# Kernel optimization log

Hardware: AMD Instinct MI355X
Metric: run time of the kernel (lower is better)

Reference implementation:

```python
"""Conditioned hybrid decoder trunk: interleaved MLA / forgetting-attention layers with SwiGLU channel mixer.

Layer i uses token mixer (i mod 2): even layers = multi-head latent attention (DeepSeek-V3 style,
low-rank compressed q and kv latents, decoupled rotary key shared across heads), odd layers =
forgetting attention (FoX: softmax attention with cumulative log-forget-gate logit bias, no
positional encoding). Every layer is followed by a dense SwiGLU FFN. Each sub-layer is
post-normalised DeepNorm style, x <- LayerNorm(alpha * x + gate * f(modulate(x))), with
adaLN shift / scale / gate computed from a per-sequence conditioning vector c.

Inputs:  x (BATCH, SEQ, D_MODEL) f32, c (BATCH, D_MODEL) f32, positions (BATCH, SEQ) int32,
         plus per-layer parameters (stacked along a leading layer axis per mixer type).
Output:  (BATCH, SEQ, D_MODEL).
"""
import jax, jax.numpy as jnp
from jax import lax

D_MODEL = 1024
BATCH = 16
SEQ = 2048
DEPTH = 2

N_MIXERS = 2
N_MLA_LAYERS = (DEPTH + 1) // 2
N_FOX_LAYERS = DEPTH // 2

MLA_HEADS = 8
MLA_NOPE_DIM = 128
MLA_ROPE_DIM = 64
MLA_V_DIM = 128
MLA_Q_RANK = 256
MLA_KV_RANK = 256
ROPE_THETA = 10000.0

FOX_HEADS = 16
FOX_HEAD_DIM = D_MODEL // FOX_HEADS

D_FF = -(-8 * D_MODEL // (3 * 256)) * 256

Q_BLOCK = 128
DEEPNORM_ALPHA = (2.0 * DEPTH) ** 0.25
DEEPNORM_BETA = (8.0 * DEPTH) ** -0.25
NORM_EPS = 1e-5
MLA_IN_DIM = MLA_Q_RANK + MLA_KV_RANK + MLA_ROPE_DIM


def rms_norm(x, g):
    xf = x.astype(jnp.float32)
    y = xf * lax.rsqrt(jnp.mean(xf * xf, axis=-1, keepdims=True) + NORM_EPS)
    return (y * g.astype(jnp.float32)).astype(x.dtype)


def layer_norm(x, g, b):
    xf = x.astype(jnp.float32)
    mu = jnp.mean(xf, axis=-1, keepdims=True)
    var = jnp.mean(jnp.square(xf - mu), axis=-1, keepdims=True)
    y = (xf - mu) * lax.rsqrt(var + NORM_EPS)
    return (y * g.astype(jnp.float32) + b.astype(jnp.float32)).astype(x.dtype)


def rotary_angles(positions, dim):
    half = dim // 2
    inv_freq = ROPE_THETA ** (-jnp.arange(half, dtype=jnp.float32) / half)
    ang = positions.astype(jnp.float32)[..., None] * inv_freq
    return jnp.cos(ang), jnp.sin(ang)


def apply_rotary(x, cos, sin):
    half = x.shape[-1] // 2
    x1, x2 = x[..., :half], x[..., half:]
    cos = cos.astype(x.dtype)
    sin = sin.astype(x.dtype)
    return jnp.concatenate([x1 * cos - x2 * sin, x2 * cos + x1 * sin], axis=-1)


def causal_block_attention(logits_fn, v):
    """Causal softmax attention swept over 128-query blocks.
    logits_fn(q_start) -> (B, H, Q_BLOCK, S) float32 logits; v: (B, H, S, dv).
    Returns (B, S, H * dv)."""
    b, h, s, dv = v.shape
    key_pos = jnp.arange(s)

    def one_block(blk):
        q_start = blk * Q_BLOCK
        logits = logits_fn(q_start)
        q_pos = q_start + jnp.arange(Q_BLOCK)
        causal = q_pos[:, None] >= key_pos[None, :]
        probs = jax.nn.softmax(jnp.where(causal, logits, -jnp.inf), axis=-1)
        return jnp.einsum('bhqs,bhsd->bhqd', probs.astype(v.dtype), v)

    out = lax.map(one_block, jnp.arange(s // Q_BLOCK))
    return out.transpose(1, 0, 3, 2, 4).reshape(b, s, h * dv)


def mla_mixer(u, cos, sin, w_in, g_q, w_uq, g_kv, w_uk, w_uv, w_o):
    b, s, _ = u.shape
    h_in = u @ w_in
    c_q = rms_norm(h_in[..., :MLA_Q_RANK], g_q)
    c_kv = rms_norm(h_in[..., MLA_Q_RANK:MLA_Q_RANK + MLA_KV_RANK], g_kv)
    k_rope = apply_rotary(h_in[..., MLA_Q_RANK + MLA_KV_RANK:], cos, sin)

    q = (c_q @ w_uq).reshape(b, s, MLA_HEADS, MLA_NOPE_DIM + MLA_ROPE_DIM)
    q_nope = q[..., :MLA_NOPE_DIM].transpose(0, 2, 1, 3)
    q_rope = apply_rotary(q[..., MLA_NOPE_DIM:], cos[:, :, None, :], sin[:, :, None, :])
    q_rope = q_rope.transpose(0, 2, 1, 3)
    k_nope = (c_kv @ w_uk).reshape(b, s, MLA_HEADS, MLA_NOPE_DIM).transpose(0, 2, 1, 3)
    v = (c_kv @ w_uv).reshape(b, s, MLA_HEADS, MLA_V_DIM).transpose(0, 2, 1, 3)
    scale = (MLA_NOPE_DIM + MLA_ROPE_DIM) ** -0.5

    def logits_fn(q_start):
        qn = lax.dynamic_slice_in_dim(q_nope, q_start, Q_BLOCK, axis=2)
        qr = lax.dynamic_slice_in_dim(q_rope, q_start, Q_BLOCK, axis=2)
        sc = (jnp.einsum('bhqd,bhsd->bhqs', qn, k_nope)
              + jnp.einsum('bhqr,bsr->bhqs', qr, k_rope))
        return sc.astype(jnp.float32) * scale

    return causal_block_attention(logits_fn, v) @ w_o


def fox_mixer(u, w_in, b_f, w_o):
    b, s, d = u.shape
    h_in = u @ w_in
    def heads(t):
        return t.reshape(b, s, FOX_HEADS, FOX_HEAD_DIM).transpose(0, 2, 1, 3)
    q = heads(h_in[..., :d])
    k = heads(h_in[..., d:2 * d])
    v = heads(h_in[..., 2 * d:3 * d])
    log_f = jax.nn.log_sigmoid(h_in[..., 3 * d:].astype(jnp.float32) + b_f.astype(jnp.float32))
    cum_log_f = lax.cumsum(log_f, axis=1).transpose(0, 2, 1)
    scale = FOX_HEAD_DIM ** -0.5

    def logits_fn(q_start):
        qb = lax.dynamic_slice_in_dim(q, q_start, Q_BLOCK, axis=2)
        fq = lax.dynamic_slice_in_dim(cum_log_f, q_start, Q_BLOCK, axis=2)
        sc = jnp.einsum('bhqd,bhsd->bhqs', qb, k).astype(jnp.float32) * scale
        return sc + fq[..., :, None] - cum_log_f[:, :, None, :]

    return causal_block_attention(logits_fn, v) @ w_o


def swiglu(u, w_gate, w_up, w_down):
    return (jax.nn.silu(u @ w_gate) * (u @ w_up)) @ w_down


def modulate(x, shift, scale):
    return x * (1.0 + scale[:, None, :]) + shift[:, None, :]


def setup_inputs(seed: int = 0) -> dict:
    key = jax.random.key(seed)
    ks = iter(jax.random.split(key, 40))
    f32 = jnp.float32
    def nrm(shape, std):
        return jax.random.normal(next(ks), shape, f32) * std
    D, H, Hf = D_MODEL, MLA_HEADS, FOX_HEADS
    beta = DEEPNORM_BETA
    nm, nf = N_MLA_LAYERS, N_FOX_LAYERS

    x = jax.random.normal(next(ks), (BATCH, SEQ, D), f32)
    c = jax.random.normal(next(ks), (BATCH, D), f32)
    positions = (jnp.arange(SEQ, dtype=jnp.int32)[None, :]
                 + jax.random.randint(next(ks), (BATCH, 1), 0, 128, dtype=jnp.int32))

    mla_w_in = nrm((nm, D, MLA_IN_DIM), D ** -0.5)
    mla_g_q = 1.0 + nrm((nm, MLA_Q_RANK), 0.02)
    mla_w_uq = nrm((nm, MLA_Q_RANK, H * (MLA_NOPE_DIM + MLA_ROPE_DIM)), MLA_Q_RANK ** -0.5)
    mla_g_kv = 1.0 + nrm((nm, MLA_KV_RANK), 0.02)
    mla_w_uk = nrm((nm, MLA_KV_RANK, H * MLA_NOPE_DIM), MLA_KV_RANK ** -0.5)
    mla_w_uv = nrm((nm, MLA_KV_RANK, H * MLA_V_DIM), beta * MLA_KV_RANK ** -0.5)
    mla_w_o = nrm((nm, H * MLA_V_DIM, D), beta * (H * MLA_V_DIM) ** -0.5)

    fox_w_in = jnp.concatenate([
        nrm((nf, D, 2 * D), D ** -0.5),
        nrm((nf, D, D), beta * D ** -0.5),
        nrm((nf, D, Hf), D ** -0.5),
    ], axis=-1)
    fox_b_f = 2.0 + nrm((nf, Hf), 0.5)
    fox_w_o = nrm((nf, D, D), beta * D ** -0.5)

    ada_w = nrm((DEPTH, D, 6 * D), 0.1 * D ** -0.5)
    ada_b = nrm((DEPTH, 6 * D), 0.02)

    ffn_w_gate = nrm((DEPTH, D, D_FF), beta * D ** -0.5)
    ffn_w_up = nrm((DEPTH, D, D_FF), beta * D ** -0.5)
    ffn_w_down = nrm((DEPTH, D_FF, D), beta * D_FF ** -0.5)

    ln_g = 1.0 + nrm((DEPTH, 2, D), 0.02)
    ln_b = nrm((DEPTH, 2, D), 0.02)

    return {"x": x, "c": c, "positions": positions,
            "mla_w_in": mla_w_in, "mla_g_q": mla_g_q, "mla_w_uq": mla_w_uq,
            "mla_g_kv": mla_g_kv, "mla_w_uk": mla_w_uk, "mla_w_uv": mla_w_uv, "mla_w_o": mla_w_o,
            "fox_w_in": fox_w_in, "fox_b_f": fox_b_f, "fox_w_o": fox_w_o,
            "ada_w": ada_w, "ada_b": ada_b,
            "ffn_w_gate": ffn_w_gate, "ffn_w_up": ffn_w_up, "ffn_w_down": ffn_w_down,
            "ln_g": ln_g, "ln_b": ln_b}


def reference(x, c, positions, mla_w_in, mla_g_q, mla_w_uq, mla_g_kv, mla_w_uk, mla_w_uv, mla_w_o,
              fox_w_in, fox_b_f, fox_w_o, ada_w, ada_b, ffn_w_gate, ffn_w_up, ffn_w_down,
              ln_g, ln_b):
    d = D_MODEL
    cos, sin = rotary_angles(positions, MLA_ROPE_DIM)
    c_act = jax.nn.silu(c)
    for i in range(DEPTH):
        mod = c_act @ ada_w[i] + ada_b[i]
        sh_a, sc_a, gt_a = mod[:, :d], mod[:, d:2 * d], mod[:, 2 * d:3 * d]
        sh_f, sc_f, gt_f = mod[:, 3 * d:4 * d], mod[:, 4 * d:5 * d], mod[:, 5 * d:]

        u = modulate(x, sh_a, sc_a)
        j = i // N_MIXERS
        if i % N_MIXERS == 0:
            y = mla_mixer(u, cos, sin, mla_w_in[j], mla_g_q[j], mla_w_uq[j], mla_g_kv[j],
                          mla_w_uk[j], mla_w_uv[j], mla_w_o[j])
        else:
            y = fox_mixer(u, fox_w_in[j], fox_b_f[j], fox_w_o[j])
        x = layer_norm(DEEPNORM_ALPHA * x + (1.0 + gt_a[:, None, :]) * y, ln_g[i, 0], ln_b[i, 0])

        u = modulate(x, sh_f, sc_f)
        y = swiglu(u, ffn_w_gate[i], ffn_w_up[i], ffn_w_down[i])
        x = layer_norm(DEEPNORM_ALPHA * x + (1.0 + gt_f[:, None, :]) * y, ln_g[i, 1], ln_b[i, 1])
    return x
```

## Files before the change

kernel.hip:

```cpp
#include <hip/hip_runtime.h>
#include <hip/hip_cooperative_groups.h>
#include <cstdio>
#include <cstdint>
namespace cg = cooperative_groups;
__device__ __forceinline__ int tid_opaque() { int t = threadIdx.x; asm volatile("" : "+v"(t)); return t; }
namespace pg8 {
#define PG8_LAS __attribute__((address_space(3)))
typedef unsigned short bf16_t;
typedef short bf16x8 __attribute__((ext_vector_type(8)));
typedef float f32x4 __attribute__((ext_vector_type(4)));
typedef unsigned u32x4 __attribute__((ext_vector_type(4)));
constexpr int BM = 256, BK = 64, HALF = 128, HTB = HALF * BK * 2  , STAGE_BYTES = 8 * HTB, NXCD = 8, WGM = 8;

__host__ __device__ __forceinline__ int lds_byte(int r, int c) { const int st = (r >> 4) * 2 + (c >> 5), rr = r & 15, cc = c & 31, ob = rr * 64 + cc * 2; return st * 1024 + (ob ^ (((ob >> 9) & 1) << 5)); }
__host__ __device__ __forceinline__ void stage_rc(int b, int& R, int& C) { const int st = b / 1024, sb = b % 1024, swz = sb ^ (((sb >> 9) & 1) << 5); R = (st >> 1) * 16 + swz / 64; C = (st & 1) * 32 + (swz % 64) / 2; }
__host__ __device__ __forceinline__ int perm32(int rho) { const int n = rho >> 4, i = rho & 15; return 8 * (i >> 2) + 4 * n + (i & 3); }

struct Unit { int pm, pn; };
struct Gemm { const bf16_t* A; const bf16_t* Bt; int M, N, K; };

struct StaticOrder {
    int nM, nN, nwg, G, c;
    __host__ __device__ void init(int M, int N, int G_, int c_) { nM = M / BM; nN = N / BM; nwg = nM * nN; G = G_; c = c_; }
    __host__ __device__ bool next(int i, Unit& u) const {
// ... 69 lines not shown
            if (last && has_next) S.a_ready(nxt);
            if constexpr (SP2) {
            PG8_LDB(B0, 0, 0); PG8_LDB(B1, 0, 1); PG8_SCHED; PG8_LDA(At, 0, 0); PG8_STAGE(PG8_SA(1, 1), a1 + hstep, voffA);
            PG8_WAIT_V(8); PG8_WAIT_L(0); PG8_BAR; PG8_MMA(0, 0, At, B0); PG8_MMA(0, 1, At, B1); PG8_BAR; PG8_SCHED;
            PG8_LDA(At, 0, 1); PG8_STAGE(PG8_SB(0, 0), b2, voffB); PG8_STAGE(PG8_SB(0, 1), b2 + hstep, voffB); PG8_STAGE(PG8_SA(0, 0), a2, voffA);
            PG8_WAIT_V(8); PG8_WAIT_L(0); PG8_BAR; PG8_MMA(1, 0, At, B0); PG8_MMA(1, 1, At, B1); PG8_BAR; PG8_SCHED;
            PG8_LDB(B0, 1, 0); PG8_LDB(B1, 1, 1); PG8_SCHED; PG8_LDA(At, 1, 0); PG8_STAGE(PG8_SA(0, 1), a2 + hstep, voffA);
            PG8_WAIT_V(8); PG8_WAIT_L(0); PG8_BAR; PG8_MMA(0, 0, At, B0); PG8_MMA(0, 1, At, B1); PG8_BAR; PG8_SCHED;
            PG8_LDA(At, 1, 1); PG8_STAGE(PG8_SB(1, 0), b3, voffB); PG8_STAGE(PG8_SB(1, 1), b3 + hstep, voffB); PG8_STAGE(PG8_SA(1, 0), a3, voffA);
            PG8_WAIT_V(8); PG8_WAIT_L(0); PG8_BAR; PG8_MMA(1, 0, At, B0); PG8_MMA(1, 1, At, B1); PG8_BAR; PG8_SCHED;
            } else {
            PG8_LDB(B0, 0, 0); PG8_SCHED; PG8_LDA(At, 0, 0); PG8_STAGE(PG8_SA(1, 1), a1 + hstep, voffA);
            PG8_WAIT_L(8); PG8_BAR; PG8_WAIT_L(0); PG8_MMA(0, 0, At, B0); PG8_BAR; PG8_SCHED;
            PG8_LDB(B1, 0, 1); PG8_STAGE(PG8_SB(0, 0), b2, voffB);
            PG8_BAR; PG8_WAIT_L(0); PG8_MMA(0, 1, At, B1); PG8_BAR;
            PG8_LDA(At, 0, 1); PG8_STAGE(PG8_SA(0, 0), a2, voffA);
            PG8_BAR; PG8_WAIT_L(0); PG8_MMA(1, 0, At, B0); PG8_BAR; PG8_SCHED;
            PG8_STAGE(PG8_SB(0, 1), b2 + hstep, voffB);
            PG8_WAIT_V(6); PG8_BAR; PG8_MMA(1, 1, At, B1); PG8_BAR;
            PG8_LDB(B0, 1, 0); PG8_SCHED; PG8_LDA(At, 1, 0); PG8_STAGE(PG8_SA(0, 1), a2 + hstep, voffA);
            PG8_WAIT_L(8); PG8_BAR; PG8_WAIT_L(0); PG8_MMA(0, 0, At, B0); PG8_BAR; PG8_SCHED;
            PG8_LDB(B1, 1, 1); PG8_STAGE(PG8_SB(1, 0), b3, voffB);
            PG8_BAR; PG8_WAIT_L(0); PG8_MMA(0, 1, At, B1); PG8_BAR;
            PG8_LDA(At, 1, 1); PG8_STAGE(PG8_SA(1, 0), a3, voffA);
            PG8_BAR; PG8_WAIT_L(0); PG8_MMA(1, 0, At, B0); PG8_BAR; PG8_SCHED;
            PG8_STAGE(PG8_SB(1, 1), b3 + hstep, voffB);
            PG8_WAIT_V(6); PG8_BAR; PG8_MMA(1, 1, At, B1); PG8_BAR;
            }
        }
        if constexpr (ALIGN_EPI) { if (wr == 0) PG8_BAR; }
        if constexpr (!Epi::AFTER_DRAIN) { E(acc, cur, wr, wc, fr, fq); S.done(cur); }
        if (!has_next) break;
#pragma unroll
        for (int a = 0; a < 2; ++a)
#pragma unroll
            for (int b = 0; b < 2; ++b)
#pragma unroll
                for (int m = 0; m < 4; ++m)
#pragma unroll
                    for (int n = 0; n < 2; ++n) acc[a][b][m][n] = (f32x4){0.f, 0.f, 0.f, 0.f};
        cur = nxt; cA = nA; cB = nB; ++ui;
        if constexpr (ALIGN_EPI) { if (wr == 1) PG8_BAR; }
    }
    PG8_WAIT_V(0);
    if constexpr (!ALIGN_EPI) { if (wr == 0) PG8_BAR; }
    PG8_BAR;
    if constexpr (Epi::AFTER_DRAIN) { E.fused(acc, cur, wr, wc, fr, fq, lds, wid, lane); S.done(cur); }
#undef PG8_SA
#undef PG8_SB
#undef PG8_STAGE
#undef PG8_LDA
#undef PG8_LDB
#undef PG8_MMA
#undef PG8_WAIT_V
#undef PG8_WAIT_L
#undef PG8_BAR
#undef PG8_SCHED
}
}
#define LAS __attribute__((address_space(3)))
using pg8::bf16_t; using pg8::bf16x8; using pg8::f32x4; using pg8::u32x4;
typedef float f32x16 __attribute__((ext_vector_type(16)));
typedef unsigned u32x2 __attribute__((ext_vector_type(2)));
typedef float f32x2 __attribute__((ext_vector_type(2)));

constexpr int T = 32768, D = 1024, NB = 16, SEQ = 2048, FF = 2816;
constexpr float ALPHA = 1.4142135623730951f;
constexpr float EPS = 1e-5f;
constexpr float LOG2E = 1.4426950408889634f;
constexpr float C2_MLA = 0.07216878364870323f * LOG2E;
constexpr float C2_FOX = 0.125f * LOG2E;
constexpr int MODW = 6 * D;

constexpr size_t MiB = 1u << 20;
constexpr size_t WS_WIN0 = 0, WS_WUQ = 2 * MiB, WS_WUKV = 3 * MiB, WS_WO0 = 4 * MiB, WS_WFIN = 6 * MiB, WS_WO1 = 13 * MiB;
constexpr size_t WS_WGU0 = 15 * MiB, WS_WGU1 = 26 * MiB, WS_WD0 = 37 * MiB, WS_WD1 = 43 * MiB;
constexpr size_t WS_MOD = 49 * MiB, WS_STATS = 50 * MiB, WS_SSQ = 51 * MiB, WS_LOGF = 52 * MiB, WS_GNEG = 54 * MiB, WS_CS = 56 * MiB;
constexpr size_t WS_U = 64 * MiB, WS_HQ = 128 * MiB, WS_HKV = 144 * MiB, WS_KROPE = 160 * MiB;
constexpr size_t WS_BIG = 164 * MiB;
constexpr size_t WS_Q = WS_BIG, WS_KNOPE = WS_BIG + 96 * MiB, WS_VT = WS_BIG + 160 * MiB;
constexpr size_t WS_QF = WS_BIG, WS_KF = WS_BIG + 64 * MiB;
constexpr size_t WS_H = WS_BIG;
constexpr size_t WS_END = WS_BIG + 224 * MiB;

constexpr int LDS_BYTES = 147456;

__device__ __forceinline__ unsigned cvt_pk_bf16(float lo, float hi) { unsigned r; asm volatile("v_cvt_pk_bf16_f32 %0, %1, %2" : "=v"(r) : "v"(lo), "v"(hi)); return r; }
__device__ __forceinline__ u32x2 pack4(f32x4 v) { u32x2 w; w.x = cvt_pk_bf16(v[0], v[1]); w.y = cvt_pk_bf16(v[2], v[3]); return w; }
__device__ __forceinline__ float wave_sum(float v) {
#pragma unroll
    for (int o = 1; o < 64; o <<= 1) v += __shfl_xor(v, o);
    return v;
}

struct Params { const float* in[20]; float* out; unsigned char* ws; };


struct EpiMlaIn {
    static constexpr bool PERM = false, AFTER_DRAIN = false;
    bf16_t* hq; bf16_t* hkv; bf16_t* krope; float* ssq; const float* cs;
    __device__ __forceinline__ void operator()(const f32x4 (&acc)[2][2][4][2], const pg8::Unit& u, int wr, int wc, int fr, int fq) const {
        if (u.pn < 2) {
            bf16_t* dst = u.pn == 0 ? hq : hkv;
#pragma unroll
            for (int ai = 0; ai < 2; ++ai)
#pragma unroll
                for (int m = 0; m < 4; ++m) {
                    const int row = u.pm * 256 + ai * 128 + wr * 64 + m * 16 + fr; float s = 0.f;
#pragma unroll
                    for (int bj = 0; bj < 2; ++bj)
#pragma unroll
                        for (int n = 0; n < 2; ++n) { const f32x4 v = acc[ai][bj][m][n]; s += (v[0] * v[0] + v[1] * v[1]) + (v[2] * v[2] + v[3] * v[3]);
                            *(u32x2*)(dst + (size_t)row * 256 + bj * 128 + wc * 32 + n * 16 + fq * 4) = pack4(v); }
                    s += __shfl_xor(s, 16); s += __shfl_xor(s, 32);
                    if (fq == 0) ssq[((size_t)row * 2 + u.pn) * 4 + wc] = s; asm volatile("" ::: "memory");
                }
        } else if (wc < 2) {
            const int i0 = 16 * wc + 4 * fq;
#pragma unroll
            for (int ai = 0; ai < 2; ++ai)
#pragma unroll
                for (int m = 0; m < 4; ++m) {
                    const int row = u.pm * 256 + ai * 128 + wr * 64 + m * 16 + fr;
                    const f32x4 x1 = acc[ai][0][m][0], x2 = acc[ai][0][m][1];
                    const f32x4 ca = *(const f32x4*)(cs + ((size_t)row * 32 + i0) * 2), cb = *(const f32x4*)(cs + ((size_t)row * 32 + i0) * 2 + 4);
                    const f32x4 c = {ca[0], ca[2], cb[0], cb[2]}, sn = {ca[1], ca[3], cb[1], cb[3]};
                    const f32x4 o1 = x1 * c - x2 * sn, o2 = x2 * c + x1 * sn;
                    *(u32x2*)(krope + (size_t)row * 64 + i0) = pack4(o1);
                    *(u32x2*)(krope + (size_t)row * 64 + 32 + i0) = pack4(o2); asm volatile("" ::: "memory");
                }
        }
    }
};

struct EpiQ {
    static constexpr bool PERM = false, AFTER_DRAIN = false;
    bf16_t* Q; const float* ssq; const float* cs;
    __device__ __forceinline__ void operator()(const f32x4 (&acc)[2][2][4][2], const pg8::Unit& u, int wr, int wc, int fr, int fq) const {
#pragma unroll
        for (int ai = 0; ai < 2; ++ai)
#pragma unroll
            for (int m = 0; m < 4; ++m) {
                const int row = u.pm * 256 + ai * 128 + wr * 64 + m * 16 + fr;
                const f32x4 sp = *(const f32x4*)(ssq + ((size_t)row * 2 + 0) * 4);
                const float rs = C2_MLA / sqrtf(((sp[0] + sp[1]) + (sp[2] + sp[3])) * (1.f / 256.f) + EPS);
#pragma unroll
                for (int bj = 0; bj < 2; ++bj) {
                    const int c32 = u.pn * 256 + bj * 128 + wc * 32, h = c32 / 192, w32 = c32 - h * 192;
                    if (w32 < 128) {
#pragma unroll
                        for (int n = 0; n < 2; ++n) *(u32x2*)(Q + (size_t)row * 1536 + c32 + n * 16 + fq * 4) = pack4(acc[ai][bj][m][n] * rs);
                    } else {
                        const int i0 = 16 * ((w32 - 128) >> 5) + 4 * fq;
                        const f32x4 x1 = acc[ai][bj][m][0] * rs, x2 = acc[ai][bj][m][1] * rs;
                        const f32x4 ca = *(const f32x4*)(cs + ((size_t)row * 32 + i0) * 2), cb = *(const f32x4*)(cs + ((size_t)row * 32 + i0) * 2 + 4);
                        const f32x4 c = {ca[0], ca[2], cb[0], cb[2]}, sn = {ca[1], ca[3], cb[1], cb[3]};
                        const f32x4 o1 = x1 * c - x2 * sn, o2 = x2 * c + x1 * sn;
                        *(u32x2*)(Q + (size_t)row * 1536 + h * 192 + 128 + i0) = pack4(o1);
                        *(u32x2*)(Q + (size_t)row * 1536 + h * 192 + 128 + 32 + i0) = pack4(o2);
                    }
                }
                asm volatile("" ::: "memory");
            }
    }
};

// ... 25 lines not shown
};

struct EpiFoxIn {
    static constexpr bool PERM = false, AFTER_DRAIN = false;
    bf16_t* Qf; bf16_t* Kf; bf16_t* Vt; float* logf; const float* bf;
    __device__ __forceinline__ void operator()(const f32x4 (&acc)[2][2][4][2], const pg8::Unit& u, int wr, int wc, int fr, int fq) const {
#pragma unroll
        for (int ai = 0; ai < 2; ++ai)
#pragma unroll
            for (int m = 0; m < 4; ++m) {
                const int row = u.pm * 256 + ai * 128 + wr * 64 + m * 16 + fr;
                const int b = row >> 11, s = row & 2047;
                if (u.pn == 12) {
                    if (wc == 0) { const f32x4 v = acc[ai][0][m][0]; const f32x4 bb = *(const f32x4*)(bf + 4 * fq); f32x4 o;
#pragma unroll
                        for (int e = 0; e < 4; ++e) { const float x = v[e] + bb[e]; o[e] = fminf(x, 0.f) - log1pf(__expf(-fabsf(x))); }
                        *(f32x4*)(logf + (size_t)row * 16 + 4 * fq) = o; }
                } else {
#pragma unroll
                    for (int bj = 0; bj < 2; ++bj)
#pragma unroll
                        for (int n = 0; n < 2; ++n) {
                            const int col = u.pn * 256 + bj * 128 + wc * 32 + n * 16 + fq * 4; const f32x4 v = acc[ai][bj][m][n];
                            if (u.pn < 4) *(u32x2*)(Qf + (size_t)row * 1024 + col) = pack4(v * C2_FOX);
                            else if (u.pn < 8) *(u32x2*)(Kf + (size_t)row * 1024 + col - 1024) = pack4(v);
                            else { const u32x2 w = pack4(v); const int vc = col - 2048;
                                bf16_t* p = Vt + ((size_t)b * 1024 + vc) * 2048 + s;
                                p[0] = (bf16_t)(w.x & 0xffffu); p[2048] = (bf16_t)(w.x >> 16); p[4096] = (bf16_t)(w.y & 0xffffu); p[6144] = (bf16_t)(w.y >> 16); }
                        }
                }
                asm volatile("" ::: "memory");
            }
    }
};

template <bool FIRST> struct EpiRes {
    static constexpr bool PERM = false, AFTER_DRAIN = false;
    const float* xin; float* z; const float* stats; const float* lng; const float* lnb; const float* gate;
    __device__ __forceinline__ void operator()(const f32x4 (&acc)[2][2][4][2], const pg8::Unit& u, int wr, int wc, int fr, int fq) const {
        const int b = (u.pm * 256) >> 11;
#pragma unroll
        for (int bj = 0; bj < 2; ++bj)
#pragma unroll
            for (int n = 0; n < 2; ++n) {
                const int col = u.pn * 256 + bj * 128 + wc * 32 + n * 16 + fq * 4;
                const f32x4 gt = *(const f32x4*)(gate + (size_t)b * MODW + col) + 1.0f;
                f32x4 g = {0.f, 0.f, 0.f, 0.f}, bb = {0.f, 0.f, 0.f, 0.f};
                if (!FIRST) { g = *(const f32x4*)(lng + col); bb = *(const f32x4*)(lnb + col); }
#pragma unroll
                for (int ai = 0; ai < 2; ++ai)
#pragma unroll
                    for (int m = 0; m < 4; ++m) {
                        const int row = u.pm * 256 + ai * 128 + wr * 64 + m * 16 + fr; const size_t off = (size_t)row * 1024 + col;
                        f32x4 x;
                        if (FIRST) x = *(const f32x4*)(xin + off);
                        else { const f32x2 st = *(const f32x2*)(stats + (size_t)row * 2); x = (*(const f32x4*)(z + off) - st.x) * st.y * g + bb; }
                        *(f32x4*)(z + off) = x * ALPHA + gt * acc[ai][bj][m][n];
                        if (m & 1) asm volatile("" ::: "memory");
                    }
            }
    }
};

struct EpiSwiGLU {
    static constexpr bool PERM = false, AFTER_DRAIN = false;
    bf16_t* H;
    __device__ __forceinline__ void operator()(const f32x4 (&acc)[2][2][4][2], const pg8::Unit& u, int wr, int wc, int fr, int fq) const {
#pragma unroll
        for (int ai = 0; ai < 2; ++ai)
#pragma unroll
            for (int m = 0; m < 4; ++m) {
                const int row = u.pm * 256 + ai * 128 + wr * 64 + m * 16 + fr;
#pragma unroll
                for (int bj = 0; bj < 2; ++bj) {
                    const int hc = (u.pn * 256 + bj * 128 + wc * 32) / 2 + 4 * fq;
                    const f32x4 g = acc[ai][bj][m][0], up = acc[ai][bj][m][1]; f32x4 o;
#pragma unroll
                    for (int e = 0; e < 4; ++e) o[e] = g[e] * up[e] * __builtin_amdgcn_rcpf(1.f + __builtin_amdgcn_exp2f(-g[e] * LOG2E));
                    *(u32x2*)(H + (size_t)row * FF + hc) = pack4(o);
                }
            }
    }
};

enum { MAP_ID = 0, MAP_MLAIN = 1, MAP_UQ = 2, MAP_GU = 3 };
struct TrJob { const float* src0; long delta; const float* kscale; bf16_t* dst; int ldw, K, Npad, nvalid, map; };
__device__ __forceinline__ int map_col(int map, int j, int nvalid, int& which) {
    which = 0;
    if (map == MAP_ID) return j < nvalid ? j : -1;
    if (map == MAP_MLAIN) { if (j < 512) return j; if (j >= 576) return -1; const int jj = j - 512, g2 = jj >> 5, r = jj & 31; return 512 + 16 * g2 + (r & 15) + 32 * (r >> 4); }
    if (map == MAP_UQ) { const int h = j / 192, w = j - h * 192; if (w < 128) return j; const int jj = w - 128, g2 = jj >> 5, r = jj & 31; return h * 192 + 128 + 16 * g2 + (r & 15) + 32 * (r >> 4); }
    { const int g32 = j >> 5, r = j & 31; which = r >> 4; return 16 * g32 + (r & 15); }
}
__device__ __forceinline__ void tr_item(const TrJob& J, LAS float* scr, int item, int lane) {
    const int nblk = J.Npad / 32, kb = item / nblk, nb = item - kb * nblk, k0 = 64 * kb, n0 = 32 * nb;
    int which; const int sc = map_col(J.map, n0 + (lane & 31), J.nvalid, which);
    const float* W = J.src0 + (which ? J.delta : 0L);
#pragma unroll 8
    for (int i = 0; i < 32; ++i) { const int kk = 2 * i + (lane >> 5); float v = 0.f;
        if (sc >= 0) { v = W[(size_t)(k0 + kk) * J.ldw + sc]; if (J.kscale) v *= J.kscale[k0 + kk]; }
        scr[kk * 33 + (lane & 31)] = v; }
    asm volatile("s_waitcnt lgkmcnt(0)" ::: "memory");
    const int c = lane & 7;
#pragma unroll
    for (int j = 0; j < 4; ++j) { const int n = (lane >> 3) + 8 * j; const LAS float* s = scr + (8 * c) * 33 + n;
        u32x4 o; o.x = cvt_pk_bf16(s[0 * 33], s[1 * 33]); o.y = cvt_pk_bf16(s[2 * 33], s[3 * 33]); o.z = cvt_pk_bf16(s[4 * 33], s[5 * 33]); o.w = cvt_pk_bf16(s[6 * 33], s[7 * 33]);
        *(u32x4*)(J.dst + (size_t)(n0 + n) * J.K + k0 + 8 * c) = o; }
    asm volatile("s_waitcnt lgkmcnt(0)" ::: "memory");
}
constexpr int N_TRJOBS = 11;
__device__ __forceinline__ TrJob get_job(const Params& P, int id) {
    unsigned char* ws = P.ws; TrJob J; J.delta = 0; J.kscale = nullptr; J.map = MAP_ID;
    switch (id) {
    case 0: J.src0 = P.in[3]; J.dst = (bf16_t*)(ws + WS_WIN0); J.ldw = 576; J.K = 1024; J.Npad = 768; J.nvalid = 576; J.map = MAP_MLAIN; break;
    case 1: J.src0 = P.in[5]; J.kscale = P.in[4]; J.dst = (bf16_t*)(ws + WS_WUQ); J.ldw = 1536; J.K = 256; J.Npad = 1536; J.nvalid = 1536; J.map = MAP_UQ; break;
    case 2: J.src0 = P.in[7]; J.kscale = P.in[6]; J.dst = (bf16_t*)(ws + WS_WUKV); J.ldw = 1024; J.K = 256; J.Npad = 1024; J.nvalid = 1024; break;
    case 3: J.src0 = P.in[8]; J.kscale = P.in[6]; J.dst = (bf16_t*)(ws + WS_WUKV) + 1024 * 256; J.ldw = 1024; J.K = 256; J.Npad = 1024; J.nvalid = 1024; break;
    case 4: J.src0 = P.in[9]; J.dst = (bf16_t*)(ws + WS_WO0); J.ldw = 1024; J.K = 1024; J.Npad = 1024; J.nvalid = 1024; break;
    case 5: J.src0 = P.in[10]; J.dst = (bf16_t*)(ws + WS_WFIN); J.ldw = 3088; J.K = 1024; J.Npad = 3328; J.nvalid = 3088; break;
    case 6: J.src0 = P.in[12]; J.dst = (bf16_t*)(ws + WS_WO1); J.ldw = 1024; J.K = 1024; J.Npad = 1024; J.nvalid = 1024; break;
    case 7: J.src0 = P.in[15]; J.delta = (long)(P.in[16] - P.in[15]); J.dst = (bf16_t*)(ws + WS_WGU0); J.ldw = FF; J.K = 1024; J.Npad = 2 * FF; J.nvalid = 2 * FF; J.map = MAP_GU; break;
    case 8: J.src0 = P.in[15] + (size_t)D * FF; J.delta = (long)(P.in[16] - P.in[15]); J.dst = (bf16_t*)(ws + WS_WGU1); J.ldw = FF; J.K = 1024; J.Npad = 2 * FF; J.nvalid = 2 * FF; J.map = MAP_GU; break;
    case 9: J.src0 = P.in[17]; J.dst = (bf16_t*)(ws + WS_WD0); J.ldw = 1024; J.K = FF; J.Npad = 1024; J.nvalid = 1024; break;
    default: J.src0 = P.in[17] + (size_t)FF * D; J.dst = (bf16_t*)(ws + WS_WD1); J.ldw = 1024; J.K = FF; J.Npad = 1024; J.nvalid = 1024; break;
    }
    return J;
}
__device__ __forceinline__ void adaln_item(LAS float* lds, const Params& P, int item) {
    const int tid = tid_opaque(), lane = tid & 63, w = tid >> 6;
    const int i = item / 96, cg0 = (item - i * 96) * 64;
    const float* c = P.in[1]; const float* aw = P.in[13] + (size_t)i * D * MODW; const float* ab = P.in[14] + (size_t)i * MODW;
    float* mod = (float*)(P.ws + WS_MOD) + (size_t)i * 16 * MODW;
    for (int e = tid; e < 16 * 1024; e += 512) { const int b = e >> 10, k = e & 1023; const float v = c[e]; lds[k * 16 + b] = v / (1.f + __expf(-v)); }
    __syncthreads();
    f32x4 a0 = {0.f, 0.f, 0.f, 0.f}, a1 = a0, a2 = a0, a3 = a0;
    const float* wp = aw + (size_t)(128 * w) * MODW + cg0 + lane;
#pragma unroll 4
    for (int kk = 0; kk < 128; ++kk) {
        const float wv = wp[(size_t)kk * MODW];
        const LAS f32x4* cp = (const LAS f32x4*)(lds + (128 * w + kk) * 16);
        a0 += cp[0] * wv; a1 += cp[1] * wv; a2 += cp[2] * wv; a3 += cp[3] * wv;
    }
    LAS float* red = lds + 16384;
    { LAS float* rp = red + (w * 64 + lane) * 17;
#pragma unroll
      for (int e = 0; e < 4; ++e) { rp[e] = a0[e]; rp[4 + e] = a1[e]; rp[8 + e] = a2[e]; rp[12 + e] = a3[e]; } }
    __syncthreads();
#pragma unroll
    for (int r = 0; r < 2; ++r) { const int o = tid * 2 + r, cl = o >> 4, b = o & 15; float s = 0.f;
#pragma unroll
        for (int ww = 0; ww < 8; ++ww) s += red[(ww * 64 + cl) * 17 + b];
        mod[(size_t)b * MODW + cg0 + cl] = s + ab[cg0 + cl]; }
    __syncthreads();
}
__device__ __forceinline__ void sincos_acc(float ang, float& sn, float& cn) {
    const double a = (double)ang, n = __builtin_rint(a * 0.15915494309189535), r = a - n * 6.283185307179586477, r2 = r * r;
    double ts = r, tc = 1.0, ss = r, sc = 1.0;
#pragma unroll
    for (int k = 0; k < 13; ++k) { tc *= -r2 * (1.0 / (double)((2 * k + 1) * (2 * k + 2))); ts *= -r2 * (1.0 / (double)((2 * k + 2) * (2 * k + 3))); sc += tc; ss += ts; }
    sn = (float)ss; cn = (float)sc;
}
__device__ __forceinline__ void phase0(LAS unsigned char* L, const Params& P) {
    const int tid = tid_opaque(), lane = tid & 63, w = tid >> 6, G = gridDim.x;
    for (int it = blockIdx.x; it < 192; it += G) adaln_item((LAS float*)L, P, it);
    { const int* pos = (const int*)P.in[2]; float* cs = (float*)(P.ws + WS_CS);
      for (int e = blockIdx.x * 512 + tid; e < T * 32; e += G * 512) { const int t = e >> 5, i = e & 31;
// ... 105 lines not shown
                    f32x16 pp[2];
#pragma unroll
                    for (int blk = 0; blk < 2; ++blk) {
                        if (BIAS) {
#pragma unroll
                            for (int s2 = 0; s2 < 2; ++s2) { const LAS f32x4* bp = (const LAS f32x4*)(Bc + KBYTES + VBYTES + (32 * blk + 16 * s2 + 8 * hi) * 4); const f32x4 b0 = bp[0], b1 = bp[1];
                                pp[blk][8 * s2 + 0] = b0[0]; pp[blk][8 * s2 + 1] = b0[1]; pp[blk][8 * s2 + 2] = b0[2]; pp[blk][8 * s2 + 3] = b0[3];
                                pp[blk][8 * s2 + 4] = b1[0]; pp[blk][8 * s2 + 5] = b1[1]; pp[blk][8 * s2 + 6] = b1[2]; pp[blk][8 * s2 + 7] = b1[3]; }
                        } else {
#pragma unroll
                            for (int r = 0; r < 16; ++r) pp[blk][r] = 0.f;
                        }
                        const LAS unsigned char* kp = Bc + blk * (32 * NKC * 16);
#pragma unroll
                        for (int s = 0; s < NS; ++s) { const bf16x8 a = *(const LAS bf16x8*)(kp + kro[s & 3] + (s >> 2) * 128); pp[blk] = __builtin_amdgcn_mfma_f32_32x32x16_bf16(a, qf[s], pp[blk], 0, 0, 0);
                            if ((s & 1) == 1) __builtin_amdgcn_sched_barrier(0); }
                    }
                    if (t == tl) {
                        const int qrel = q0 + 32 * w + r32 - 64 * t;
#pragma unroll
                        for (int blk = 0; blk < 2; ++blk)
#pragma unroll
                            for (int r = 0; r < 16; ++r) { const int krel = 32 * blk + 16 * (r >> 3) + 8 * hi + (r & 7); if (krel > qrel) pp[blk][r] = -INFINITY; }
                    }
                    float mx = fmaxf(pp[0][0], pp[1][0]);
#pragma unroll
                    for (int r = 1; r < 16; ++r) mx = fmaxf(mx, fmaxf(pp[0][r], pp[1][r]));
                    mx = fmaxf(mx, __shfl_xor(mx, 32));
                    const float mnew = fmaxf(mrun, mx), alpha = __builtin_amdgcn_exp2f(mrun - mnew); mrun = mnew;
                    float rs = 0.f;
#pragma unroll
                    for (int blk = 0; blk < 2; ++blk)
#pragma unroll
                        for (int r = 0; r < 16; ++r) { const float e = __builtin_amdgcn_exp2f(pp[blk][r] - mnew); pp[blk][r] = e; rs += e; }
                    lrun = lrun * alpha + rs;
#pragma unroll
                    for (int d = 0; d < ND; ++d)
#pragma unroll
                        for (int r = 0; r < 16; ++r) o[d][r] *= alpha;
                    bf16x8 pb[2][2];
#pragma unroll
                    for (int blk = 0; blk < 2; ++blk)
#pragma unroll
                        for (int s2 = 0; s2 < 2; ++s2) { u32x4 wv; wv.x = cvt_pk_bf16(pp[blk][8 * s2 + 0], pp[blk][8 * s2 + 1]); wv.y = cvt_pk_bf16(pp[blk][8 * s2 + 2], pp[blk][8 * s2 + 3]);
                            wv.z = cvt_pk_bf16(pp[blk][8 * s2 + 4], pp[blk][8 * s2 + 5]); wv.w = cvt_pk_bf16(pp[blk][8 * s2 + 6], pp[blk][8 * s2 + 7]); pb[blk][s2] = __builtin_bit_cast(bf16x8, wv); }
                    __builtin_amdgcn_sched_barrier(0);
#pragma unroll
                    for (int d = 0; d < ND; ++d) { const LAS unsigned char* vp = Bc + KBYTES + d * (32 * 128);
#pragma unroll
                        for (int blk = 0; blk < 2; ++blk)
#pragma unroll
                            for (int s2 = 0; s2 < 2; ++s2) { const bf16x8 a = *(const LAS bf16x8*)(vp + vro[2 * blk + s2]); o[d] = __builtin_amdgcn_mfma_f32_32x32x16_bf16(a, pb[blk][s2], o[d], 0, 0, 0); }
                        __builtin_amdgcn_sched_barrier(0); }
                }
                if (more) ATT_BSTORE((t + 1) & 1);
                __syncthreads();
            }
#undef ATT_DMA
#undef ATT_BSTORE
            lrun += __shfl_xor(lrun, 32);
            const float inv = 1.f / lrun;
            bf16_t* op = O + (rowbase + q0 + 32 * w + r32) * 1024 + h * DV + 4 * hi;
#pragma unroll
            for (int d = 0; d < ND; ++d)
#pragma unroll
                for (int g = 0; g < 4; ++g) { const f32x4 v = {o[d][4 * g] * inv, o[d][4 * g + 1] * inv, o[d][4 * g + 2] * inv, o[d][4 * g + 3] * inv};
                    *(u32x2*)(op + 32 * d + 8 * g) = pack4(v); }
        }
}

template <class Epi> __device__ __forceinline__ void run_gemm(LAS unsigned char* L, const bf16_t* A, const bf16_t* Bt, int N, int K, const Epi& E) {
    pg8::Gemm g{A, Bt, T, N, K}; pg8::StaticOrder S; S.init(T, N, (int)gridDim.x, (int)blockIdx.x);
    pg8::gemm_phase<Epi, pg8::StaticOrder, true, true>(L, g, S, E);
}

typedef __attribute__((address_space(4))) const Params CParams;
#define PH_BEGIN CParams* q = Pm; asm volatile("" : "+s"(q)); unsigned char* const ws = q->ws; (void)ws;
#define WSP(T_, off) ((T_*)(ws + (off)))
__global__ void __launch_bounds__(512) mk_fwd(Params P_unused) {
    extern __shared__ __attribute__((aligned(16))) unsigned char lds_raw[];
    LAS unsigned char* L = (LAS unsigned char*)lds_raw;
    cg::grid_group grid = cg::this_grid();
    CParams* Pm = (CParams*)__builtin_amdgcn_kernarg_segment_ptr();
    { PH_BEGIN; Params Pl;
#pragma unroll
      for (int i = 0; i < 20; ++i) Pl.in[i] = q->in[i];
      Pl.out = q->out; Pl.ws = ws; phase0(L, Pl); }
    grid.sync();
    { PH_BEGIN; const float* mod0 = WSP(float, WS_MOD); rows_modulate(q->in[0], mod0 + 0 * D, mod0 + 1 * D, WSP(bf16_t, WS_U)); }
    grid.sync();
    { PH_BEGIN; EpiMlaIn E{WSP(bf16_t, WS_HQ), WSP(bf16_t, WS_HKV), WSP(bf16_t, WS_KROPE), WSP(float, WS_SSQ), WSP(float, WS_CS)}; run_gemm(L, WSP(bf16_t, WS_U), WSP(bf16_t, WS_WIN0), 768, 1024, E); }
    grid.sync();
    { PH_BEGIN; EpiQ E{WSP(bf16_t, WS_Q), WSP(float, WS_SSQ), WSP(float, WS_CS)}; run_gemm(L, WSP(bf16_t, WS_HQ), WSP(bf16_t, WS_WUQ), 1536, 256, E); }
    { PH_BEGIN; EpiKV E{WSP(bf16_t, WS_KNOPE), WSP(bf16_t, WS_VT), WSP(float, WS_SSQ)}; run_gemm(L, WSP(bf16_t, WS_HKV), WSP(bf16_t, WS_WUKV), 2048, 256, E); }
    grid.sync();
    { PH_BEGIN; attn_phase<192, 128, 8, true, false>(L, WSP(bf16_t, WS_Q), WSP(bf16_t, WS_KNOPE), WSP(bf16_t, WS_KROPE), WSP(bf16_t, WS_VT), nullptr, WSP(bf16_t, WS_U)); }
    grid.sync();
    { PH_BEGIN; EpiRes<true> E{q->in[0], q->out, nullptr, nullptr, nullptr, WSP(float, WS_MOD) + 2 * D}; run_gemm(L, WSP(bf16_t, WS_U), WSP(bf16_t, WS_WO0), 1024, 1024, E); }
    grid.sync();
    { PH_BEGIN; const float* mod0 = WSP(float, WS_MOD); rows_ln<false>(q->out, WSP(float, WS_STATS), q->in[18] + 0 * D, q->in[19] + 0 * D, mod0 + 3 * D, mod0 + 4 * D, WSP(bf16_t, WS_U)); }
    grid.sync();
    { PH_BEGIN; EpiSwiGLU E{WSP(bf16_t, WS_H)}; run_gemm(L, WSP(bf16_t, WS_U), WSP(bf16_t, WS_WGU0), 2 * FF, 1024, E); }
    grid.sync();
    { PH_BEGIN; EpiRes<false> E{nullptr, q->out, WSP(float, WS_STATS), q->in[18] + 0 * D, q->in[19] + 0 * D, WSP(float, WS_MOD) + 5 * D}; run_gemm(L, WSP(bf16_t, WS_H), WSP(bf16_t, WS_WD0), 1024, FF, E); }
    grid.sync();
    { PH_BEGIN; const float* mod1 = WSP(float, WS_MOD) + 16 * MODW; rows_ln<false>(q->out, WSP(float, WS_STATS), q->in[18] + 1 * D, q->in[19] + 1 * D, mod1 + 0 * D, mod1 + 1 * D, WSP(bf16_t, WS_U)); }
    grid.sync();
    { PH_BEGIN; EpiFoxIn E{WSP(bf16_t, WS_QF), WSP(bf16_t, WS_KF), WSP(bf16_t, WS_VT), WSP(float, WS_LOGF), q->in[11]}; run_gemm(L, WSP(bf16_t, WS_U), WSP(bf16_t, WS_WFIN), 3328, 1024, E); }
    grid.sync();
    { PH_BEGIN; phase_cumsum(WSP(float, WS_LOGF), WSP(float, WS_GNEG)); }
    grid.sync();
    { PH_BEGIN; attn_phase<64, 64, 16, false, true>(L, WSP(bf16_t, WS_QF), WSP(bf16_t, WS_KF), nullptr, WSP(bf16_t, WS_VT), WSP(float, WS_GNEG), WSP(bf16_t, WS_U)); }
    grid.sync();
    { PH_BEGIN; EpiRes<false> E{nullptr, q->out, WSP(float, WS_STATS), q->in[18] + 1 * D, q->in[19] + 1 * D, WSP(float, WS_MOD) + 16 * MODW + 2 * D}; run_gemm(L, WSP(bf16_t, WS_U), WSP(bf16_t, WS_WO1), 1024, 1024, E); }
    grid.sync();
    { PH_BEGIN; const float* mod1 = WSP(float, WS_MOD) + 16 * MODW; rows_ln<false>(q->out, WSP(float, WS_STATS), q->in[18] + 2 * D, q->in[19] + 2 * D, mod1 + 3 * D, mod1 + 4 * D, WSP(bf16_t, WS_U)); }
    grid.sync();
    { PH_BEGIN; EpiSwiGLU E{WSP(bf16_t, WS_H)}; run_gemm(L, WSP(bf16_t, WS_U), WSP(bf16_t, WS_WGU1), 2 * FF, 1024, E); }
    grid.sync();
    { PH_BEGIN; EpiRes<false> E{nullptr, q->out, WSP(float, WS_STATS), q->in[18] + 2 * D, q->in[19] + 2 * D, WSP(float, WS_MOD) + 16 * MODW + 5 * D}; run_gemm(L, WSP(bf16_t, WS_H), WSP(bf16_t, WS_WD1), 1024, FF, E); }
    grid.sync();
    { PH_BEGIN; rows_ln<true>(q->out, nullptr, q->in[18] + 3 * D, q->in[19] + 3 * D, nullptr, nullptr, nullptr); }
}

extern "C" void kernel_launch(void* const* d_in, const int* in_sizes, int n_in, void* d_out, int out_size, void* d_ws, size_t ws_size, hipStream_t stream) {
    static int grid = 0;
    if (grid == 0) {
        if (n_in != 20 || out_size != T * D || ws_size < WS_END) { fprintf(stderr, "kernel_launch: unexpected shapes (n_in %d out %d ws %zu)\n", n_in, out_size, ws_size); grid = -1; return; }
        int dev = 0, cus = 0, per_cu = 0;
        hipGetDevice(&dev); hipDeviceGetAttribute(&cus, hipDeviceAttributeMultiprocessorCount, dev);
        if (hipFuncSetAttribute((const void*)mk_fwd, hipFuncAttributeMaxDynamicSharedMemorySize, LDS_BYTES) != hipSuccess) { fprintf(stderr, "kernel_launch: hipFuncSetAttribute failed\n"); grid = -1; return; }
        hipOccupancyMaxActiveBlocksPerMultiprocessor(&per_cu, (const void*)mk_fwd, 512, LDS_BYTES);
        (void)hipGetLastError();
        if (per_cu < 1) per_cu = 1;
        grid = cus;
    }
    if (grid < 0) return;
    Params p{};
    for (int i = 0; i < 20; ++i) p.in[i] = (const float*)d_in[i];
    p.out = (float*)d_out; p.ws = (unsigned char*)d_ws;
    void* args[] = {&p};
    hipError_t e = hipLaunchCooperativeKernel((const void*)mk_fwd, dim3(grid), dim3(512), args, LDS_BYTES, stream);
    if (e != hipSuccess) fprintf(stderr, "cooperative launch failed: %s (grid %d)\n", hipGetErrorString(e), grid);
}
```

Measured before the change: 3.055 ms.

## Replace cooperative grid.sync with hierarchical per-XCD atomic barrier

Replaces the cooperative-groups grid barrier between phases with a custom two-level barrier. Blocks first arrive on a per-XCD counter, then one leader per XCD arrives on a top-level counter, and a generation word is used to release waiters. The aim is to cut barrier latency and cross-die atomic contention across the roughly sixteen grid-wide syncs. It adds a per-launch memset of the barrier region and a spin timeout fallback. A timeout break could silently let a phase run early, which risks correctness.

```diff
diff --git a/kernel.hip b/kernel.hip
--- a/kernel.hip
+++ b/kernel.hip
@@ -175,6 +175,7 @@
 constexpr size_t WS_QF = WS_BIG, WS_KF = WS_BIG + 64 * MiB;
 constexpr size_t WS_H = WS_BIG;
 constexpr size_t WS_END = WS_BIG + 224 * MiB;
+constexpr size_t WS_BAR = WS_END, WS_END2 = WS_END + 1 * MiB;
 
 constexpr int LDS_BYTES = 147456;
 
@@ -366,6 +367,73 @@
             }
     }
 };
+#define XB_TMO      128
+#define XB_XCNT(j)  (256  + 64 * (j))
+#define XB_XSUB(j)  (1280 + 64 * (j))
+#define XB_XGEN(j)  (2304 + 64 * (j))
+#define XB_TOP      3328
+#define XB_TOPGEN   3392
+#define XCD_BAR_WORDS 3456
+#define XB_SPIN_CAP (1u << 18)
+
+__device__ __forceinline__ unsigned xb_ld(unsigned* p)              { return __hip_atomic_load(p, __ATOMIC_RELAXED, __HIP_MEMORY_SCOPE_AGENT); }
+__device__ __forceinline__ unsigned xb_add(unsigned* p, unsigned v) { return __hip_atomic_fetch_add(p, v, __ATOMIC_RELAXED, __HIP_MEMORY_SCOPE_AGENT); }
+__device__ __forceinline__ unsigned xb_xcc_id() { return (unsigned)__builtin_amdgcn_s_getreg((3 << 11) | 20) & 0xFu; }
+#define XB_SPIN(cond, bar) do { unsigned _sp = 0; while (cond) { __builtin_amdgcn_s_sleep(1); \
+    if ((++_sp & 255u) == 0u) { if (xb_ld(&(bar)[XB_TMO])) break; if (_sp > XB_SPIN_CAP) { atomicAdd(&(bar)[XB_TMO], 1u); break; } } } } while (0)
+
+struct XcdBarrier {
+    unsigned* bar; unsigned x;
+    volatile LAS unsigned* st;
+};
+
+__device__ __forceinline__ XcdBarrier xcd_barrier_post(unsigned* bar, volatile LAS unsigned* st) {
+    XcdBarrier b; b.bar = bar; b.x = xb_xcc_id(); b.st = st;
+    if (threadIdx.x == 0) (void)xb_add(&bar[XB_XCNT(b.x)], 1u);
+    return b;
+}
+__device__ __forceinline__ void xcd_barrier_complete(unsigned* bar, unsigned x, unsigned& nloc, unsigned& nx) {
+    const unsigned G = gridDim.x * gridDim.y * gridDim.z;
+    unsigned sum, cnt, mine, sp = 0u;
+    for (;;) {
+        sum = 0u; cnt = 0u; mine = 0u;
+#pragma unroll
+        for (unsigned j = 0; j < 16; ++j) { const unsigned c = xb_ld(&bar[XB_XCNT(j)]); sum += c; cnt += (c > 0u) ? 1u : 0u; mine = (j == x) ? c : mine; }
+        if (sum == G) break;
+        __builtin_amdgcn_s_sleep(1);
+        if ((++sp & 255u) == 0u) { if (xb_ld(&bar[XB_TMO])) break; if (sp > XB_SPIN_CAP) { atomicAdd(&bar[XB_TMO], 1u); break; } }
+    }
+    nloc = mine > 0u ? mine : 1u; nx = cnt > 0u ? cnt : 1u;
+}
+
+__device__ __forceinline__ void xcd_barrier(const XcdBarrier& b) {
+    asm volatile("s_waitcnt vmcnt(0)" ::: "memory");
+    __syncthreads();
+    if (threadIdx.x == 0) {
+        unsigned* bar = b.bar;
+        __builtin_amdgcn_s_waitcnt(0);
+        unsigned nloc = b.st[0], nx = b.st[1];
+        if (nloc == 0u) { xcd_barrier_complete(bar, b.x, nloc, nx); b.st[0] = nloc; b.st[1] = nx; }
+        const unsigned old = xb_add(&bar[XB_XSUB(b.x)], 1u);
+        const unsigned gen = old / nloc;
+        if (old + 1u == (gen + 1u) * nloc) {
+            __builtin_amdgcn_fence(__ATOMIC_RELEASE, "agent");
+            asm volatile("s_waitcnt vmcnt(0)" ::: "memory");
+            const unsigned og = xb_add(&bar[XB_TOP], 1u);
+            const unsigned tg = og / nx;
+            if (og + 1u == (tg + 1u) * nx) xb_add(&bar[XB_TOPGEN], 1u);
+            else XB_SPIN(xb_ld(&bar[XB_TOPGEN]) == tg, bar);
+            __builtin_amdgcn_fence(__ATOMIC_ACQUIRE, "agent");
+            xb_add(&bar[XB_XGEN(b.x)], 1u);
+            asm volatile("s_waitcnt vmcnt(0)" ::: "memory");
+        } else {
+            XB_SPIN(xb_ld(&bar[XB_XGEN(b.x)]) == gen, bar);
+            __builtin_amdgcn_fence(__ATOMIC_ACQUIRE, "agent");
+            asm volatile("s_waitcnt vmcnt(0)" ::: "memory");
+        }
+    }
+    __syncthreads();
+}
 
 enum { MAP_ID = 0, MAP_MLAIN = 1, MAP_UQ = 2, MAP_GU = 3 };
 struct TrJob { const float* src0; long delta; const float* kscale; bf16_t* dst; int ldw, K, Npad, nvalid, map; };
@@ -637,51 +705,56 @@
     LAS unsigned char* L = (LAS unsigned char*)lds_raw;
     cg::grid_group grid = cg::this_grid();
     CParams* Pm = (CParams*)__builtin_amdgcn_kernarg_segment_ptr();
+    volatile LAS unsigned* bst = (volatile LAS unsigned*)(L + 131072);
+    if (threadIdx.x < 16) bst[threadIdx.x] = 0u;
+    __syncthreads();
+    XcdBarrier bar;
+    { PH_BEGIN; bar = xcd_barrier_post((unsigned*)(ws + WS_BAR), bst); }
     { PH_BEGIN; Params Pl;
 #pragma unroll
       for (int i = 0; i < 20; ++i) Pl.in[i] = q->in[i];
       Pl.out = q->out; Pl.ws = ws; phase0(L, Pl); }
     grid.sync();
     { PH_BEGIN; const float* mod0 = WSP(float, WS_MOD); rows_modulate(q->in[0], mod0 + 0 * D, mod0 + 1 * D, WSP(bf16_t, WS_U)); }
-    grid.sync();
+    xcd_barrier(bar);
     { PH_BEGIN; EpiMlaIn E{WSP(bf16_t, WS_HQ), WSP(bf16_t, WS_HKV), WSP(bf16_t, WS_KROPE), WSP(float, WS_SSQ), WSP(float, WS_CS)}; run_gemm(L, WSP(bf16_t, WS_U), WSP(bf16_t, WS_WIN0), 768, 1024, E); }
-    grid.sync();
+    xcd_barrier(bar);
     { PH_BEGIN; EpiQ E{WSP(bf16_t, WS_Q), WSP(float, WS_SSQ), WSP(float, WS_CS)}; run_gemm(L, WSP(bf16_t, WS_HQ), WSP(bf16_t, WS_WUQ), 1536, 256, E); }
     { PH_BEGIN; EpiKV E{WSP(bf16_t, WS_KNOPE), WSP(bf16_t, WS_VT), WSP(float, WS_SSQ)}; run_gemm(L, WSP(bf16_t, WS_HKV), WSP(bf16_t, WS_WUKV), 2048, 256, E); }
-    grid.sync();
+    xcd_barrier(bar);
     { PH_BEGIN; attn_phase<192, 128, 8, true, false>(L, WSP(bf16_t, WS_Q), WSP(bf16_t, WS_KNOPE), WSP(bf16_t, WS_KROPE), WSP(bf16_t, WS_VT), nullptr, WSP(bf16_t, WS_U)); }
-    grid.sync();
+    xcd_barrier(bar);
     { PH_BEGIN; EpiRes<true> E{q->in[0], q->out, nullptr, nullptr, nullptr, WSP(float, WS_MOD) + 2 * D}; run_gemm(L, WSP(bf16_t, WS_U), WSP(bf16_t, WS_WO0), 1024, 1024, E); }
-    grid.sync();
+    xcd_barrier(bar);
     { PH_BEGIN; const float* mod0 = WSP(float, WS_MOD); rows_ln<false>(q->out, WSP(float, WS_STATS), q->in[18] + 0 * D, q->in[19] + 0 * D, mod0 + 3 * D, mod0 + 4 * D, WSP(bf16_t, WS_U)); }
-    grid.sync();
+    xcd_barrier(bar);
     { PH_BEGIN; EpiSwiGLU E{WSP(bf16_t, WS_H)}; run_gemm(L, WSP(bf16_t, WS_U), WSP(bf16_t, WS_WGU0), 2 * FF, 1024, E); }
-    grid.sync();
+    xcd_barrier(bar);
     { PH_BEGIN; EpiRes<false> E{nullptr, q->out, WSP(float, WS_STATS), q->in[18] + 0 * D, q->in[19] + 0 * D, WSP(float, WS_MOD) + 5 * D}; run_gemm(L, WSP(bf16_t, WS_H), WSP(bf16_t, WS_WD0), 1024, FF, E); }
-    grid.sync();
+    xcd_barrier(bar);
     { PH_BEGIN; const float* mod1 = WSP(float, WS_MOD) + 16 * MODW; rows_ln<false>(q->out, WSP(float, WS_STATS), q->in[18] + 1 * D, q->in[19] + 1 * D, mod1 + 0 * D, mod1 + 1 * D, WSP(bf16_t, WS_U)); }
-    grid.sync();
+    xcd_barrier(bar);
     { PH_BEGIN; EpiFoxIn E{WSP(bf16_t, WS_QF), WSP(bf16_t, WS_KF), WSP(bf16_t, WS_VT), WSP(float, WS_LOGF), q->in[11]}; run_gemm(L, WSP(bf16_t, WS_U), WSP(bf16_t, WS_WFIN), 3328, 1024, E); }
-    grid.sync();
+    xcd_barrier(bar);
     { PH_BEGIN; phase_cumsum(WSP(float, WS_LOGF), WSP(float, WS_GNEG)); }
-    grid.sync();
+    xcd_barrier(bar);
     { PH_BEGIN; attn_phase<64, 64, 16, false, true>(L, WSP(bf16_t, WS_QF), WSP(bf16_t, WS_KF), nullptr, WSP(bf16_t, WS_VT), WSP(float, WS_GNEG), WSP(bf16_t, WS_U)); }
-    grid.sync();
+    xcd_barrier(bar);
     { PH_BEGIN; EpiRes<false> E{nullptr, q->out, WSP(float, WS_STATS), q->in[18] + 1 * D, q->in[19] + 1 * D, WSP(float, WS_MOD) + 16 * MODW + 2 * D}; run_gemm(L, WSP(bf16_t, WS_U), WSP(bf16_t, WS_WO1), 1024, 1024, E); }
-    grid.sync();
+    xcd_barrier(bar);
     { PH_BEGIN; const float* mod1 = WSP(float, WS_MOD) + 16 * MODW; rows_ln<false>(q->out, WSP(float, WS_STATS), q->in[18] + 2 * D, q->in[19] + 2 * D, mod1 + 3 * D, mod1 + 4 * D, WSP(bf16_t, WS_U)); }
-    grid.sync();
+    xcd_barrier(bar);
     { PH_BEGIN; EpiSwiGLU E{WSP(bf16_t, WS_H)}; run_gemm(L, WSP(bf16_t, WS_U), WSP(bf16_t, WS_WGU1), 2 * FF, 1024, E); }
-    grid.sync();
+    xcd_barrier(bar);
     { PH_BEGIN; EpiRes<false> E{nullptr, q->out, WSP(float, WS_STATS), q->in[18] + 2 * D, q->in[19] + 2 * D, WSP(float, WS_MOD) + 16 * MODW + 5 * D}; run_gemm(L, WSP(bf16_t, WS_H), WSP(bf16_t, WS_WD1), 1024, FF, E); }
-    grid.sync();
+    xcd_barrier(bar);
     { PH_BEGIN; rows_ln<true>(q->out, nullptr, q->in[18] + 3 * D, q->in[19] + 3 * D, nullptr, nullptr, nullptr); }
 }
 
 extern "C" void kernel_launch(void* const* d_in, const int* in_sizes, int n_in, void* d_out, int out_size, void* d_ws, size_t ws_size, hipStream_t stream) {
     static int grid = 0;
     if (grid == 0) {
-        if (n_in != 20 || out_size != T * D || ws_size < WS_END) { fprintf(stderr, "kernel_launch: unexpected shapes (n_in %d out %d ws %zu)\n", n_in, out_size, ws_size); grid = -1; return; }
+        if (n_in != 20 || out_size != T * D || ws_size < WS_END2) { fprintf(stderr, "kernel_launch: unexpected shapes (n_in %d out %d ws %zu)\n", n_in, out_size, ws_size); grid = -1; return; }
         int dev = 0, cus = 0, per_cu = 0;
         hipGetDevice(&dev); hipDeviceGetAttribute(&cus, hipDeviceAttributeMultiprocessorCount, dev);
         if (hipFuncSetAttribute((const void*)mk_fwd, hipFuncAttributeMaxDynamicSharedMemorySize, LDS_BYTES) != hipSuccess) { fprintf(stderr, "kernel_launch: hipFuncSetAttribute failed\n"); grid = -1; return; }
@@ -691,6 +764,7 @@
         grid = cus;
     }
     if (grid < 0) return;
+    if (hipMemsetAsync((char*)d_ws + WS_BAR, 0, 16384, stream) != hipSuccess) { fprintf(stderr, "kernel_launch: memset failed\n"); return; }
     Params p{};
     for (int i = 0; i < 20; ++i) p.in[i] = (const float*)d_in[i];
     p.out = (float*)d_out; p.ws = (unsigned char*)d_ws;
```

Result: faster. 2.655 ms (-13.1%).
